# Kernel tuning notes

Hardware: AMD Instinct MI355X
Metric: run time of the kernel (lower is better)

The kernel has to match this reference:

```python
"""Hybrid decoder trunk: DEPTH layers, each with a gated parallel token-mixing sub-layer and a squared-ReLU MLP sub-layer.

Inputs:
  x         (BATCH, SEQ, D_MODEL) float32   residual stream
  mem       (BATCH, MEM_LEN, D_MODEL) float32  fixed memory tokens
  positions (BATCH, SEQ) int32              absolute token positions (rotary)
  + per-layer learned parameters stacked on a leading DEPTH axis.
Output: (BATCH, SEQ, D_MODEL) residual stream after DEPTH layers.

Per layer:
  h = RMSNorm(x)
  [q/k/v diff | MLA q-latent | MLA kv-latent + rope key | cross q | gate logits] = h @ W_in
  y_diff = DiffAttn(...) @ W_diff_o      (causal differential attention, 8 heads)
  y_mla  = MLA(...)      @ W_mla_o       (causal multi-head latent attention, 8 heads)
  y_mem  = CrossAttn(mem)@ W_cross_o     (4 heads into 256 memory tokens)
  x = x + (sig(g_diff)*y_diff + sig(g_mla)*y_mla + sig(g_mem)*y_mem) @ W_out
  x = x + relu(RMSNorm(x) @ W1)^2 @ W2
"""
import math
import jax, jax.numpy as jnp
from jax import lax
import numpy as np

D_MODEL = 1024
BATCH = 32
SEQ = 2048
DEPTH = 4

MEM_LEN = 256
ROPE_THETA = 10000.0
EPS = 1e-6
Q_BLOCK = 128
MAX_POS_OFFSET = 4096

DIFF_HEADS = 8
DIFF_HEAD_DIM = 64
DIFF_V_DIM = 2 * DIFF_HEAD_DIM
DIFF_QK_W = DIFF_HEADS * 2 * DIFF_HEAD_DIM
DIFF_V_W = DIFF_HEADS * DIFF_V_DIM

MLA_HEADS = 8
MLA_Q_LORA = 384
MLA_KV_LORA = 256
MLA_NOPE_DIM = 64
MLA_ROPE_DIM = 32
MLA_V_DIM = 64
MLA_QK_DIM = MLA_NOPE_DIM + MLA_ROPE_DIM
MLA_V_W = MLA_HEADS * MLA_V_DIM

CROSS_HEADS = 4
CROSS_HEAD_DIM = 128
CROSS_W = CROSS_HEADS * CROSS_HEAD_DIM

N_BRANCHES = 3
D_FF = 4 * D_MODEL

IN_SIZES = (DIFF_QK_W, DIFF_QK_W, DIFF_V_W, MLA_Q_LORA, MLA_KV_LORA + MLA_ROPE_DIM, CROSS_W, N_BRANCHES * D_MODEL)
IN_WIDTH = sum(IN_SIZES)


def rmsnorm(x, gain):
    xf = x.astype(jnp.float32)
    y = xf * lax.rsqrt(jnp.mean(xf * xf, axis=-1, keepdims=True) + EPS)
    return (y * gain.astype(jnp.float32)).astype(x.dtype)


def rotary_tables(positions, dim):
    inv_freq = ROPE_THETA ** (-jnp.arange(0, dim, 2, dtype=jnp.float32) / dim)
    ang = positions.astype(jnp.float32)[..., None] * inv_freq
    return jnp.cos(ang), jnp.sin(ang)


def rotary(x, cos, sin):
    xf = x.astype(jnp.float32)
    x1, x2 = jnp.split(xf, 2, axis=-1)
    return jnp.concatenate([x1 * cos - x2 * sin, x2 * cos + x1 * sin], axis=-1).astype(x.dtype)


def causal_block_attention(q, k, v, scale):
    """q,k: (B,S,H,M,Dk) with M softmax maps per head; v: (B,S,H,Dv).
    Returns (B,S,H,M,Dv): for each map m, softmax_causal(q_m k_m^T) v.
    Queries are swept in blocks of Q_BLOCK rows."""
    B, S, H, M, Dk = q.shape
    nb = S // Q_BLOCK
    qb = q.reshape(B, nb, Q_BLOCK, H, M, Dk).transpose(1, 0, 2, 3, 4, 5)
    key_pos = jnp.arange(S)

    def one_block(args):
        q_blk, blk = args
        s = jnp.einsum('bqhmd,bkhmd->bhmqk', q_blk, k).astype(jnp.float32) * scale
        q_pos = blk * Q_BLOCK + jnp.arange(Q_BLOCK)
        mask = key_pos[None, :] <= q_pos[:, None]
        s = jnp.where(mask, s, -jnp.inf)
        p = jax.nn.softmax(s, axis=-1).astype(v.dtype)
        return jnp.einsum('bhmqk,bkhd->bqhmd', p, v)

    out = lax.map(one_block, (qb, jnp.arange(nb)))
    return out.transpose(1, 0, 2, 3, 4, 5).reshape(B, S, H, M, v.shape[-1])


def diff_attention(q, k, v, q_gain, k_gain, lam_vecs, out_gain, cos, sin, layer_idx):
    B, S, _ = q.shape
    q = q.reshape(B, S, DIFF_HEADS, 2, DIFF_HEAD_DIM)
    k = k.reshape(B, S, DIFF_HEADS, 2, DIFF_HEAD_DIM)
    v = v.reshape(B, S, DIFF_HEADS, DIFF_V_DIM)
    c, s_ = cos[:, :, None, None, :], sin[:, :, None, None, :]
    q = rotary(rmsnorm(q, q_gain), c, s_)
    k = rotary(rmsnorm(k, k_gain), c, s_)
    o = causal_block_attention(q, k, v, DIFF_HEAD_DIM ** -0.5)
    lam_init = 0.8 - 0.6 * math.exp(-0.3 * layer_idx)
    lv = lam_vecs.astype(jnp.float32)
    lam = jnp.exp(jnp.sum(lv[0] * lv[1])) - jnp.exp(jnp.sum(lv[2] * lv[3])) + lam_init
    o = o[:, :, :, 0, :] - lam.astype(o.dtype) * o[:, :, :, 1, :]
    o = rmsnorm(o, out_gain) * (1.0 - lam_init)
    return o.reshape(B, S, DIFF_V_W)


def latent_attention(c_q, c_kv_kr, qa_gain, w_qb, kva_gain, w_kvb, q_gain, k_gain, cos, sin):
    B, S, _ = c_q.shape
    q = (rmsnorm(c_q, qa_gain) @ w_qb).reshape(B, S, MLA_HEADS, MLA_QK_DIM)
    q_nope, q_rope = jnp.split(q, [MLA_NOPE_DIM], axis=-1)
    q_rope = rotary(q_rope, cos[:, :, None, :], sin[:, :, None, :])
    c_kv, k_rope = jnp.split(c_kv_kr, [MLA_KV_LORA], axis=-1)
    kv = (rmsnorm(c_kv, kva_gain) @ w_kvb).reshape(B, S, MLA_HEADS, MLA_NOPE_DIM + MLA_V_DIM)
    k_nope, v = jnp.split(kv, [MLA_NOPE_DIM], axis=-1)
    k_rope = rotary(k_rope, cos, sin)
    k_rope = jnp.broadcast_to(k_rope[:, :, None, :], (B, S, MLA_HEADS, MLA_ROPE_DIM))
    q = rmsnorm(jnp.concatenate([q_nope, q_rope], axis=-1), q_gain)
    k = rmsnorm(jnp.concatenate([k_nope, k_rope], axis=-1), k_gain)
    o = causal_block_attention(q[:, :, :, None, :], k[:, :, :, None, :], v, MLA_QK_DIM ** -0.5)
    return o.reshape(B, S, MLA_V_W)


def memory_cross_attention(q, mem_n, w_mem_kv, q_gain, k_gain):
    B, S, _ = q.shape
    q = rmsnorm(q.reshape(B, S, CROSS_HEADS, CROSS_HEAD_DIM), q_gain)
    kv = (mem_n @ w_mem_kv).reshape(B, mem_n.shape[1], 2, CROSS_HEADS, CROSS_HEAD_DIM)
    k = rmsnorm(kv[:, :, 0], k_gain)
    v = kv[:, :, 1]
    s = jnp.einsum('bshd,bmhd->bhsm', q, k).astype(jnp.float32) * (CROSS_HEAD_DIM ** -0.5)
    p = jax.nn.softmax(s, axis=-1).astype(v.dtype)
    o = jnp.einsum('bhsm,bmhd->bshd', p, v)
    return o.reshape(B, S, CROSS_W)


def setup_inputs(seed: int = 0) -> dict:
    key = jax.random.key(seed)
    ks = iter(jax.random.split(key, 40))
    L = DEPTH

    def nrm(shape, fan_in, scale=1.0):
        return jax.random.normal(next(ks), shape, jnp.float32) * (scale * fan_in ** -0.5)

    def gain(shape):
        return 1.0 + 0.02 * jax.random.normal(next(ks), shape, jnp.float32)

    res_scale = (2 * DEPTH) ** -0.5
    x = jax.random.normal(next(ks), (BATCH, SEQ, D_MODEL), jnp.float32)
    mem = jax.random.normal(next(ks), (BATCH, MEM_LEN, D_MODEL), jnp.float32)
    offset = jax.random.randint(next(ks), (BATCH, 1), 0, MAX_POS_OFFSET, dtype=jnp.int32)
    positions = (offset + jnp.arange(SEQ, dtype=jnp.int32)[None, :]).astype(jnp.int32)
    return {
        "x": x,
        "mem": mem,
        "positions": positions,
        "g_mix": gain((L, D_MODEL)),
        "w_in": nrm((L, D_MODEL, IN_WIDTH), D_MODEL),
        "b_gate": 0.01 * jax.random.normal(next(ks), (L, N_BRANCHES * D_MODEL), jnp.float32),
        "diff_q_gain": gain((L, DIFF_HEAD_DIM)),
        "diff_k_gain": gain((L, DIFF_HEAD_DIM)),
        "diff_lambda": 0.1 * jax.random.normal(next(ks), (L, 4, DIFF_HEAD_DIM), jnp.float32),
        "diff_out_gain": gain((L, DIFF_V_DIM)),
        "w_diff_o": nrm((L, DIFF_V_W, D_MODEL), DIFF_V_W),
        "mla_qa_gain": gain((L, MLA_Q_LORA)),
        "w_mla_qb": nrm((L, MLA_Q_LORA, MLA_HEADS * MLA_QK_DIM), MLA_Q_LORA),
        "mla_kva_gain": gain((L, MLA_KV_LORA)),
        "w_mla_kvb": nrm((L, MLA_KV_LORA, MLA_HEADS * (MLA_NOPE_DIM + MLA_V_DIM)), MLA_KV_LORA),
        "mla_q_gain": gain((L, MLA_QK_DIM)),
        "mla_k_gain": gain((L, MLA_QK_DIM)),
        "w_mla_o": nrm((L, MLA_V_W, D_MODEL), MLA_V_W),
        "mem_gain": gain((L, D_MODEL)),
        "w_mem_kv": nrm((L, D_MODEL, 2 * CROSS_W), D_MODEL),
        "cross_q_gain": gain((L, CROSS_HEAD_DIM)),
        "cross_k_gain": gain((L, CROSS_HEAD_DIM)),
        "w_cross_o": nrm((L, CROSS_W, D_MODEL), CROSS_W),
        "w_out": nrm((L, D_MODEL, D_MODEL), D_MODEL, res_scale),
        "g_mlp": gain((L, D_MODEL)),
        "w_mlp1": nrm((L, D_MODEL, D_FF), D_MODEL),
        "w_mlp2": nrm((L, D_FF, D_MODEL), D_FF, res_scale),
    }


def reference(x, mem, positions, g_mix, w_in, b_gate, diff_q_gain, diff_k_gain, diff_lambda,
              diff_out_gain, w_diff_o, mla_qa_gain, w_mla_qb, mla_kva_gain, w_mla_kvb,
              mla_q_gain, mla_k_gain, w_mla_o, mem_gain, w_mem_kv, cross_q_gain, cross_k_gain,
              w_cross_o, w_out, g_mlp, w_mlp1, w_mlp2):
    B, S, D = x.shape
    cos_d, sin_d = rotary_tables(positions, DIFF_HEAD_DIM)
    cos_r, sin_r = rotary_tables(positions, MLA_ROPE_DIM)
    split_idx = np.cumsum(IN_SIZES)[:-1].tolist()

    for l in range(DEPTH):
        h = rmsnorm(x, g_mix[l])
        dq, dk, dv, c_q, c_kv_kr, xq, gate_logits = jnp.split(h @ w_in[l], split_idx, axis=-1)

        y_diff = diff_attention(dq, dk, dv, diff_q_gain[l], diff_k_gain[l], diff_lambda[l],
                                diff_out_gain[l], cos_d, sin_d, l) @ w_diff_o[l]
        y_mla = latent_attention(c_q, c_kv_kr, mla_qa_gain[l], w_mla_qb[l], mla_kva_gain[l],
                                 w_mla_kvb[l], mla_q_gain[l], mla_k_gain[l], cos_r, sin_r) @ w_mla_o[l]
        mem_n = rmsnorm(mem, mem_gain[l])
        y_mem = memory_cross_attention(xq, mem_n, w_mem_kv[l], cross_q_gain[l], cross_k_gain[l]) @ w_cross_o[l]

        gates = jax.nn.sigmoid((gate_logits + b_gate[l]).reshape(B, S, N_BRANCHES, D))
        merged = gates[:, :, 0] * y_diff + gates[:, :, 1] * y_mla + gates[:, :, 2] * y_mem
        x = x + merged @ w_out[l]

        u = rmsnorm(x, g_mlp[l]) @ w_mlp1[l]
        x = x + jnp.square(jax.nn.relu(u)) @ w_mlp2[l]
    return x
```

## Files before the change

kernel.hip:

```cpp
#include <hip/hip_runtime.h>
#include <hip/hip_cooperative_groups.h>
#include <stdint.h>
#include <stdio.h>
namespace cg = cooperative_groups;

typedef unsigned short bf16_t;
using bf16x8 = __attribute__((ext_vector_type(8))) short;
using f32x16 = __attribute__((ext_vector_type(16))) float;
typedef unsigned u4 __attribute__((ext_vector_type(4)));
typedef unsigned u2 __attribute__((ext_vector_type(2)));
typedef float f4 __attribute__((ext_vector_type(4)));
#define DI __device__ __forceinline__
#define MFMA(a, b, c) __builtin_amdgcn_mfma_f32_32x32x16_bf16((a), (b), (c), 0, 0, 0)

constexpr int T = 65536, DM = 1024, NB = 32, SEQ = 2048, NL = 4, MEML = 256, MEMR = NB * MEML;
constexpr int NTHR = 512;
constexpr int DUP_K = -1;
constexpr float EPSV = 1e-6f;
constexpr int WIN_N = 7424;
constexpr int WIN_GATE0 = 4352;

constexpr size_t MiB = 1024ull * 1024ull;
constexpr size_t OFF_XB = 0;
constexpr size_t OFF_QD = OFF_XB + 128 * MiB;
constexpr size_t OFF_KD = OFF_QD + 128 * MiB;
constexpr size_t OFF_VDT = OFF_KD + 128 * MiB;
constexpr size_t OFF_CQ = OFF_VDT + 128 * MiB;
constexpr size_t OFF_CKV = OFF_CQ + 48 * MiB;
constexpr size_t OFF_KR = OFF_CKV + 32 * MiB;
constexpr size_t OFF_XQ = OFF_KR + 8 * MiB;
constexpr size_t OFF_QM = OFF_XQ + 64 * MiB;
constexpr size_t OFF_KM = OFF_QM + 96 * MiB;
constexpr size_t OFF_VMT = OFF_KM + 96 * MiB;
constexpr size_t OFF_MEMB = OFF_VMT + 64 * MiB;
constexpr size_t OFF_KC = OFF_MEMB + 16 * MiB;
constexpr size_t OFF_VCT = OFF_KC + 8 * MiB;
constexpr size_t OFF_SSQX = OFF_VCT + 8 * MiB;
constexpr size_t OFF_SSQCQ = OFF_SSQX + 2 * MiB;
constexpr size_t OFF_SSQCKV = OFF_SSQCQ + 1 * MiB;
constexpr size_t OFF_SSQMEM = OFF_SSQCKV + 1 * MiB;
constexpr size_t OFF_W = OFF_SSQMEM + 1 * MiB;
constexpr size_t OFF_U = OFF_QD;
constexpr size_t W_IN = 0;
constexpr size_t W_MEM = W_IN + (size_t)WIN_N * 1024;
constexpr size_t W_QB = W_MEM + 1024 * 1024;
constexpr size_t W_KVB = W_QB + 1024 * 384;
constexpr size_t W_DO = W_KVB + 1024 * 256;
constexpr size_t W_MO = W_DO + 1024 * 1024;
constexpr size_t W_CO = W_MO + 1024 * 768;
constexpr size_t W_OUT = W_CO + 1024 * 512;
constexpr size_t W_1 = W_OUT + 1024 * 1024;
constexpr size_t W_2 = W_1 + 4096 * 1024;
constexpr size_t W_END = W_2 + 4096 * 1024;
constexpr size_t WS_NEED = OFF_W + W_END * 2;

constexpr int LDS_ROW = 144;
constexpr int CS_LD = 132;
constexpr int CS_BYTES = 256 * CS_LD * 4;
constexpr int RS_OFF = 2 * 512 * LDS_ROW;
constexpr int LDS_BYTES = RS_OFF + 1024;

__constant__ float INVF64[32] = {1.000000000e+00f,7.498942614e-01f,5.623413324e-01f,4.216965139e-01f,3.162277639e-01f,2.371373773e-01f,1.778279394e-01f,1.333521307e-01f,1.000000015e-01f,7.498941571e-02f,5.623413250e-02f,4.216965288e-02f,3.162277490e-02f,2.371373773e-02f,1.778279431e-02f,1.333521493e-02f,9.999999776e-03f,7.498941850e-03f,5.623413250e-03f,4.216964822e-03f,3.162277630e-03f,2.371373586e-03f,1.778279431e-03f,1.333521446e-03f,1.000000047e-03f,7.498942432e-04f,5.623413017e-04f,4.216965172e-04f,3.162277571e-04f,2.371373703e-04f,1.778279402e-04f,1.333521504e-04f};
__constant__ float INVF32[16] = {1.000000000e+00f,5.623413324e-01f,3.162277639e-01f,1.778279394e-01f,1.000000015e-01f,5.623413250e-02f,3.162277490e-02f,1.778279431e-02f,9.999999776e-03f,5.623413250e-03f,3.162277630e-03f,1.778279431e-03f,1.000000047e-03f,5.623413017e-04f,3.162277571e-04f,1.778279402e-04f};

struct Params {
  const float* in[27];
  float* out;
  char* ws;
  int ph_lo, ph_hi;
  int dupk, per;
};

typedef __bf16 bf2_t __attribute__((ext_vector_type(2)));
typedef float fl2_t __attribute__((ext_vector_type(2)));
DI unsigned pack2(float a, float b) { fl2_t f = {a, b}; bf2_t r = __builtin_convertvector(f, bf2_t); return __builtin_bit_cast(unsigned, r); }
DI u4 pack8(const float* v) { u4 u; u.x = pack2(v[0], v[1]); u.y = pack2(v[2], v[3]); u.z = pack2(v[4], v[5]); u.w = pack2(v[6], v[7]); return u; }
DI int ltid() { int t = threadIdx.x; asm volatile("" : "+v"(t)); return t; }
DI int crow(int i, int h) { return (i & 3) + 8 * (i >> 2) + 4 * h; }
DI void rot_cs(int pos, float invf, float& c, float& s) {
  const float ang = (float)pos * invf;
  double rev = (double)ang * 0.15915494309189535;
  rev -= floor(rev);
  const float rf = (float)rev;
  c = __builtin_amdgcn_cosf(rf);
  s = __builtin_amdgcn_sinf(rf);
}
DI void load8(const float* Cs, int r, int q, float* v) {
  const f4 a = *(const f4*)(Cs + r * CS_LD + q * 8);
  const f4 b = *(const f4*)(Cs + r * CS_LD + q * 8 + 4);
  v[0] = a.x; v[1] = a.y; v[2] = a.z; v[3] = a.w; v[4] = b.x; v[5] = b.y; v[6] = b.z; v[7] = b.w;
}

template <int MI, int NI, int WGN, bool FDB>
DI void gemm_mainloop(const bf16_t* __restrict__ A, int lda, const bf16_t* __restrict__ B, int ldb, int K, f32x16 (&acc)[MI][NI], char* smem) {
  constexpr int BM = (8 / WGN) * MI * 32, BN = WGN * NI * 32;
  constexpr int ASZ = BM * 64, STAGE = (BM + BN) * 64;
  constexpr int NGA = BM / 128, NGB = BN / 128, NLD = NGA + NGB;
  static_assert(4 * STAGE <= RS_OFF, "ring");
  const int tid = ltid(), lane = tid & 63, wave = tid >> 6, l31 = lane & 31, h = lane >> 5;
  const int wu = __builtin_amdgcn_readfirstlane(wave);
  const int wm = wave / WGN, wn = wave % WGN;
  const int lrow = lane >> 2, lchk = (lane & 3) ^ ((lane >> 4) & 3);
  const bf16_t* ga = A + (size_t)(wu * NGA * 16 + lrow) * lda + lchk * 8;
  const bf16_t* gb = B + (size_t)(wu * NGB * 16 + lrow) * ldb + lchk * 8;
#pragma unroll
  for (int mi = 0; mi < MI; ++mi)
#pragma unroll
    for (int ni = 0; ni < NI; ++ni)
#pragma unroll
      for (int i = 0; i < 16; ++i) acc[mi][ni][i] = 0.f;
  auto issue = [&](int j) {
    char* st = smem + (j & 3) * STAGE;
    const int k0 = j * 32;
#pragma unroll
    for (int i = 0; i < NGA; ++i)
      __builtin_amdgcn_global_load_lds((const unsigned*)(ga + (size_t)(i * 16) * lda + k0), (unsigned*)(st + (wu * NGA + i) * 1024), 16, 0, 0);
#pragma unroll
    for (int i = 0; i < NGB; ++i)
      __builtin_amdgcn_global_load_lds((const unsigned*)(gb + (size_t)(i * 16) * ldb + k0), (unsigned*)(st + ASZ + (wu * NGB + i) * 1024), 16, 0, 0);
  };
  asm volatile("s_waitcnt vmcnt(0)" ::: "memory");
  __syncthreads();
  const int nk = K >> 5;
  issue(0); issue(1); issue(2);
  const int sw = (l31 >> 2) & 3;
  const int oa = (wm * MI * 32 + l31) * 64, ob = ASZ + (wn * NI * 32 + l31) * 64;
  const int c0 = ((0 + h) ^ sw) * 16, c1 = ((2 + h) ^ sw) * 16;
#pragma unroll 1
  for (int j = 0; j < nk; ++j) {
    if (j + 2 < nk) asm volatile("s_waitcnt vmcnt(%0)" ::"n"(2 * NLD) : "memory");
    else if (j + 1 < nk) asm volatile("s_waitcnt vmcnt(%0)" ::"n"(NLD) : "memory");
    else asm volatile("s_waitcnt vmcnt(0)" ::: "memory");
    asm volatile("s_waitcnt lgkmcnt(0)" ::: "memory");
    __builtin_amdgcn_s_barrier();
    if (j + 3 < nk) issue(j + 3);
    const char* st = smem + (j & 3) * STAGE;
    const char* pa = st + oa;
    const char* pb = st + ob;
    bf16x8 fa0[MI], fb0[NI], fa1[MI], fb1[NI];
#pragma unroll
    for (int mi = 0; mi < MI; ++mi) fa0[mi] = *(const bf16x8*)(pa + mi * 2048 + c0);
#pragma unroll
    for (int ni = 0; ni < NI; ++ni) fb0[ni] = *(const bf16x8*)(pb + ni * 2048 + c0);
    if (FDB) {
#pragma unroll
      for (int mi = 0; mi < MI; ++mi) fa1[mi] = *(const bf16x8*)(pa + mi * 2048 + c1);
#pragma unroll
      for (int ni = 0; ni < NI; ++ni) fb1[ni] = *(const bf16x8*)(pb + ni * 2048 + c1);
    }
#pragma unroll
    for (int mi = 0; mi < MI; ++mi)
#pragma unroll
      for (int ni = 0; ni < NI; ++ni) acc[mi][ni] = MFMA(fa0[mi], fb0[ni], acc[mi][ni]);
    __builtin_amdgcn_sched_barrier(0);
    if (!FDB) {
#pragma unroll
      for (int mi = 0; mi < MI; ++mi) fa1[mi] = *(const bf16x8*)(pa + mi * 2048 + c1);
#pragma unroll
      for (int ni = 0; ni < NI; ++ni) fb1[ni] = *(const bf16x8*)(pb + ni * 2048 + c1);
    }
#pragma unroll
    for (int mi = 0; mi < MI; ++mi)
#pragma unroll
      for (int ni = 0; ni < NI; ++ni) acc[mi][ni] = MFMA(fa1[mi], fb1[ni], acc[mi][ni]);
    __builtin_amdgcn_sched_barrier(0);
  }
  asm volatile("s_waitcnt lgkmcnt(0)" ::: "memory");
  __builtin_amdgcn_s_barrier();
}

DI void fill_rs(float* rs, const float* ssq, int nparts, int pstride, int row0, float invK) {
  const int t = ltid();
  if (t < 256) {
    float r = 1.f;
    if (ssq) {
      float s = 0.f;
      for (int p = 0; p < nparts; ++p) s += ssq[(size_t)p * pstride + row0 + t];
      r = rsqrtf(s * invK + EPSV);
    }
    rs[t] = r;
  }
}

enum { EP_HEADROT = 0, EP_VT, EP_PLAIN, EP_KROPE, EP_NORM128, EP_QB, EP_KVB, EP_RES, EP_MLP1 };

struct Tile {
  int epi, row0, cb;
  bf16_t* dst; int ldd;
  const float* gain;
  float* ssq_out;
  const float* xsrc;
  float oscale;
};

DI void map_regular(int it, int bid, int NCB, int& rb, int& CB) {
  const int xcd = bid & 7, slot = bid >> 3;
  const int c = xcd * NCB + it;
  const int cgrp = c >> 5, rgrp = c & 31;
  rb = rgrp * 8 + (slot >> 2);
  CB = cgrp * 4 + (slot & 3);
}

template <int DK, int DV, int NM, bool CAUSAL>
DI void attn_block(const bf16_t* __restrict__ Q, int ldq, const bf16_t* __restrict__ Kg, int ldk, const bf16_t* __restrict__ Vt, int ldv,
                   int nkt, int q0, bf16_t* O, int ldo, float sc, float lam, const float* og, float omul, char* smem) {
  constexpr int KW = NM * DK, KS = (KW + 8) * 2, KCH = KW / 8;
  constexpr int KBYTES = 64 * KS, VBYTES = DV * LDS_ROW, STAGE = KBYTES + VBYTES;
  constexpr int NKC = 64 * KCH, NKL = (NKC + NTHR - 1) / NTHR;
  constexpr int NVC = DV * 8, NVL = NVC / NTHR;
  static_assert(NVC % NTHR == 0, "v chunks");
  static_assert(2 * STAGE <= CS_BYTES, "lds");
  constexpr int NKC16 = DK / 16, NDVB = DV / 32;
  const int tid = ltid(), lane = tid & 63, wave = tid >> 6, h = lane >> 5, l31 = lane & 31;
  const int wq = (NM == 2) ? (wave & 3) : wave;
  const int mymap = (NM == 2) ? (wave >> 2) : 0;
  const int q0w = q0 + wq * 32;

  bf16x8 qf[NKC16];
  {
    const bf16_t* qp = Q + (size_t)(wq * 32 + l31) * ldq + mymap * DK + h * 8;
#pragma unroll
    for (int kc = 0; kc < NKC16; ++kc) qf[kc] = *(const bf16x8*)(qp + kc * 16);
  }
  f32x16 o[NDVB];
#pragma unroll
  for (int d = 0; d < NDVB; ++d)
#pragma unroll
    for (int i = 0; i < 16; ++i) o[d][i] = 0.f;
  f32x16 lacc;
#pragma unroll
  for (int i = 0; i < 16; ++i) lacc[i] = 0.f;
  u4 onesu; onesu.x = onesu.y = onesu.z = onesu.w = 0x3F803F80u;
  const bf16x8 ones = __builtin_bit_cast(bf16x8, onesu);

  u4 rk[NKL], rv[NVL];
  auto gload = [&](int kt) {
#pragma unroll
    for (int i = 0; i < NKL; ++i) {
      const int c = tid + i * NTHR;
      if (NKC % NTHR == 0 || c < NKC) {
        const int r = c / KCH, cc = c % KCH;
        rk[i] = *(const u4*)(Kg + (size_t)(kt * 64 + r) * ldk + cc * 8);
      }
    }
#pragma unroll
    for (int i = 0; i < NVL; ++i) {
      const int c = tid + i * NTHR;
      const int r = c >> 3, cc = c & 7;
      rv[i] = *(const u4*)(Vt + (size_t)r * ldv + kt * 64 + cc * 8);
    }
  };
  auto swrite = [&](int s) {
    char* base = smem + s * STAGE;
#pragma unroll
    for (int i = 0; i < NKL; ++i) {
      const int c = tid + i * NTHR;
      if (NKC % NTHR == 0 || c < NKC) {
        const int r = c / KCH, cc = c % KCH;
        *(u4*)(base + r * KS + cc * 16) = rk[i];
      }
    }
#pragma unroll
    for (int i = 0; i < NVL; ++i) {
      const int c = tid + i * NTHR;
      const int r = c >> 3, cc = c & 7;
      *(u4*)(base + KBYTES + r * LDS_ROW + cc * 16) = rv[i];
    }
  };

  __syncthreads();
  gload(0);
  swrite(0);
  __syncthreads();
  for (int kt = 0; kt < nkt; ++kt) {
    const bool more = (kt + 1 < nkt);
    if (more) gload(kt + 1);
    const bool skip = CAUSAL && (kt * 64 > q0w + 31);
    if (!skip) {
      const char* base = smem + (kt & 1) * STAGE;
      f32x16 s[2];
#pragma unroll
      for (int sb = 0; sb < 2; ++sb) {
#pragma unroll
        for (int i = 0; i < 16; ++i) s[sb][i] = 0.f;
        const char* pk = base + (sb * 32 + l31) * KS + (mymap * DK + h * 8) * 2;
#pragma unroll
        for (int kc = 0; kc < NKC16; ++kc) {
          const bf16x8 a = *(const bf16x8*)(pk + kc * 32);
          s[sb] = MFMA(a, qf[kc], s[sb]);
        }
        __builtin_amdgcn_sched_barrier(0);
      }
      const bool need_mask = CAUSAL && (kt * 64 + 63 > q0w);
#pragma unroll
      for (int sb = 0; sb < 2; ++sb)
#pragma unroll
        for (int i = 0; i < 16; ++i) {
          float pz = __builtin_amdgcn_exp2f(s[sb][i]);
          if (need_mask) {
            const int key = kt * 64 + sb * 32 + crow(i, h);
            if (key > q0w + l31) pz = 0.f;
          }
          s[sb][i] = pz;
        }
      const char* pv = base + KBYTES + l31 * LDS_ROW + h * 16;
#pragma unroll
      for (int ks = 0; ks < 4; ++ks) {
        u4 pu;
        pu.x = pack2(s[ks >> 1][(ks & 1) * 8 + 0], s[ks >> 1][(ks & 1) * 8 + 1]);
        pu.y = pack2(s[ks >> 1][(ks & 1) * 8 + 2], s[ks >> 1][(ks & 1) * 8 + 3]);
        pu.z = pack2(s[ks >> 1][(ks & 1) * 8 + 4], s[ks >> 1][(ks & 1) * 8 + 5]);
        pu.w = pack2(s[ks >> 1][(ks & 1) * 8 + 6], s[ks >> 1][(ks & 1) * 8 + 7]);
        const bf16x8 pf = __builtin_bit_cast(bf16x8, pu);
        lacc = MFMA(ones, pf, lacc);
#pragma unroll
        for (int d = 0; d < NDVB; ++d) {
          const u4 au = *(const u4*)(pv + d * 32 * LDS_ROW + ks * 32);
          o[d] = MFMA(__builtin_bit_cast(bf16x8, au), pf, o[d]);
        }
        __builtin_amdgcn_sched_barrier(0);
      }
    }
    if (more) swrite((kt + 1) & 1);
    __syncthreads();
  }
  const float l_tot = lacc[0];
  const float inv = 1.f / l_tot;
#pragma unroll
  for (int d = 0; d < NDVB; ++d)
#pragma unroll
    for (int i = 0; i < 16; ++i) o[d][i] *= inv;

  float rn_out = 1.f;
  if (NM == 2) {
    float* buf = (float*)smem;
    if (wave >= 4) {
#pragma unroll
      for (int d = 0; d < NDVB; ++d)
#pragma unroll
        for (int i = 0; i < 16; ++i) buf[(d * 16 + i) * 256 + (wave & 3) * 64 + lane] = o[d][i];
    }
    __syncthreads();
    if (wave < 4) {
      float ss = 0.f;
#pragma unroll
      for (int d = 0; d < NDVB; ++d) {
#pragma unroll
        for (int i = 0; i < 16; ++i) {
          const float v = o[d][i] - lam * buf[(d * 16 + i) * 256 + wave * 64 + lane];
          o[d][i] = v;
          ss += v * v;
        }
        __builtin_amdgcn_sched_barrier(0);
      }
      ss += __shfl_xor(ss, 32);
      rn_out = rsqrtf(ss * (1.f / DV) + EPSV) * omul;
    }
  }
  if (NM == 1 || wave < 4) {
    bf16_t* op = O + (size_t)(wq * 32 + l31) * ldo + 4 * h;
#pragma unroll
    for (int d = 0; d < NDVB; ++d)
#pragma unroll
      for (int g = 0; g < 4; ++g) {
        f4 gg = {1.f, 1.f, 1.f, 1.f};
        if (NM == 2) gg = *(const f4*)(og + d * 32 + 8 * g + 4 * h);
        u2 u;
        u.x = pack2(o[d][4 * g + 0] * rn_out * gg.x, o[d][4 * g + 1] * rn_out * gg.y);
        u.y = pack2(o[d][4 * g + 2] * rn_out * gg.z, o[d][4 * g + 3] * rn_out * gg.w);
        *(u2*)(op + d * 32 + 8 * g) = u;
      }
  }
}

DI void prep_tile(const float* __restrict__ src, int N, const float* __restrict__ gain, bf16_t* __restrict__ dst, int Kp, int nmode, int kmode, int kt, int nt, char* smem) {
  float* tile = (float*)smem;
  const int tid = ltid();
  __syncthreads();
  {
    const int n = tid & 63;
    const int np = nt * 64 + n;
    int ns = np; bool nv = true;
    if (nmode == 1) {
      if (np < 3712) ns = np;
      else if (np < 3840) { ns = np; nv = (np < 3744); }
      else if (np < 4352) ns = np - 96;
      else ns = np - 96;
    } else if (nmode == 2) {
      const int hh = np >> 7, j = np & 127;
      nv = j < 96; ns = hh * 96 + j;
    }
#pragma unroll
    for (int j = 0; j < 8; ++j) {
      const int kk = (tid >> 6) + 8 * j;
      const int kp = kt * 64 + kk;
      int ks = kp; bool kv = true;
      if (kmode == 1) { const int hh = kp / 96, jj = kp % 96; kv = jj < 64; ks = hh * 64 + jj; }
      float v = 0.f;
      if (nv && kv) { v = src[(size_t)ks * N + ns]; if (gain) v *= gain[ks]; }
      tile[n * 65 + kk] = v;
    }
  }
  __syncthreads();
  {
    const int n = tid >> 3, kc = tid & 7;
    float v[8];
#pragma unroll
    for (int e = 0; e < 8; ++e) v[e] = tile[n * 65 + kc * 8 + e];
    *(u4*)(dst + (size_t)(nt * 64 + n) * Kp + kt * 64 + kc * 8) = pack8(v);
  }
}

DI void prep_item(const Params& p, int l, int it, char* smem) {
  bf16_t* W = (bf16_t*)(p.ws + OFF_W);
  const float* src; const float* gain = nullptr; bf16_t* dst; int N, Kp, nmode = 0, kmode = 0, nkt, loc;
  if (it < 1856)      { loc = it;        src = p.in[4] + (size_t)l * 1024 * 7328; N = 7328; gain = p.in[3] + l * 1024; dst = W + W_IN; Kp = 1024; nmode = 1; nkt = 16; }
  else if (it < 2112) { loc = it - 1856; src = p.in[19] + (size_t)l * 1024 * 1024; N = 1024; gain = p.in[18] + l * 1024; dst = W + W_MEM; Kp = 1024; nkt = 16; }
  else if (it < 2208) { loc = it - 2112; src = p.in[12] + (size_t)l * 384 * 768; N = 768; gain = p.in[11] + l * 384; dst = W + W_QB; Kp = 384; nmode = 2; nkt = 6; }
  else if (it < 2272) { loc = it - 2208; src = p.in[14] + (size_t)l * 256 * 1024; N = 1024; gain = p.in[13] + l * 256; dst = W + W_KVB; Kp = 256; nkt = 4; }
  else if (it < 2528) { loc = it - 2272; src = p.in[10] + (size_t)l * 1024 * 1024; N = 1024; dst = W + W_DO; Kp = 1024; nkt = 16; }
  else if (it < 2720) { loc = it - 2528; src = p.in[17] + (size_t)l * 512 * 1024; N = 1024; dst = W + W_MO; Kp = 768; kmode = 1; nkt = 12; }
  else if (it < 2848) { loc = it - 2720; src = p.in[22] + (size_t)l * 512 * 1024; N = 1024; dst = W + W_CO; Kp = 512; nkt = 8; }
  else if (it < 3104) { loc = it - 2848; src = p.in[23] + (size_t)l * 1024 * 1024; N = 1024; dst = W + W_OUT; Kp = 1024; nkt = 16; }
  else if (it < 4128) { loc = it - 3104; src = p.in[25] + (size_t)l * 1024 * 4096; N = 4096; gain = p.in[24] + l * 1024; dst = W + W_1; Kp = 1024; nkt = 16; }
  else                { loc = it - 4128; src = p.in[26] + (size_t)l * 4096 * 1024; N = 1024; dst = W + W_2; Kp = 4096; nkt = 64; }
  prep_tile(src, N, gain, dst, Kp, nmode, kmode, loc % nkt, loc / nkt, smem);
}
DI void prep_range(const Params& p, int l, int lo, int hi, char* smem) {
  for (int it = lo + blockIdx.x; it < hi; it += gridDim.x) prep_item(p, l, it, smem);
}

DI void phase_init(const Params& p) {
  const int tid_ = ltid(); const int lane = tid_ & 63, gw = blockIdx.x * 8 + (tid_ >> 6), GW = gridDim.x * 8;
  bf16_t* XB = (bf16_t*)(p.ws + OFF_XB); bf16_t* MB = (bf16_t*)(p.ws + OFF_MEMB);
  float* SX = (float*)(p.ws + OFF_SSQX); float* SM = (float*)(p.ws + OFF_SSQMEM);
  for (int r = gw; r < T + MEMR; r += GW) {
    const bool isx = r < T;
    const float* src = isx ? p.in[0] + (size_t)r * 1024 : p.in[1] + (size_t)(r - T) * 1024;
    bf16_t* dst = isx ? XB + (size_t)r * 1024 : MB + (size_t)(r - T) * 1024;
    float ss = 0.f;
#pragma unroll
    for (int j = 0; j < 4; ++j) {
      const f4 v = *(const f4*)(src + j * 256 + lane * 4);
      ss += v.x * v.x + v.y * v.y + v.z * v.z + v.w * v.w;
      u2 u; u.x = pack2(v.x, v.y); u.y = pack2(v.z, v.w);
      *(u2*)(dst + j * 256 + lane * 4) = u;
    }
#pragma unroll
    for (int m = 32; m >= 1; m >>= 1) ss += __shfl_xor(ss, m);
    if (isx) { if (lane < 8) SX[(size_t)lane * T + r] = (lane == 0) ? ss : 0.f; }
    else if (lane == 0) SM[r - T] = ss;
  }
}

DI void run_epilogue(const Params& p, const Tile& t, char* smem) {
  float* Cs = (float*)smem;
  float* rs = (float*)(smem + RS_OFF);
  const int tid = ltid();
  const int q = tid & 15, rsub = tid >> 4;
  const int* pos = (const int*)p.in[2];
  if (t.epi == EP_VT) {
    const int c = tid >> 2, rq = tid & 3;
#pragma unroll
    for (int j = 0; j < 8; ++j) {
      float v[8];
#pragma unroll
      for (int e = 0; e < 8; ++e) { const int r = rq * 64 + j * 8 + e; v[e] = Cs[r * CS_LD + c] * rs[r]; }
      bf16_t* d16 = t.dst + (size_t)c * t.ldd + rq * 64 + (j >> 1) * 16;
      u2 lo, hi; lo.x = pack2(v[0], v[1]); lo.y = pack2(v[2], v[3]); hi.x = pack2(v[4], v[5]); hi.y = pack2(v[6], v[7]);
      *(u2*)(d16 + ((j & 1) ? 4 : 0)) = lo;
      *(u2*)(d16 + ((j & 1) ? 12 : 8)) = hi;
    }
    return;
  }
#pragma unroll 1
  for (int pass = 0; pass < 8; ++pass) {
    const int r = rsub + 32 * pass;
    const int row = t.row0 + r;
    float v[8];
    load8(Cs, r, q, v);
    const float rsv = rs[r];
#pragma unroll
    for (int e = 0; e < 8; ++e) v[e] *= rsv;
    switch (t.epi) {
      case EP_HEADROT: {
        float ss = 0.f;
#pragma unroll
        for (int e = 0; e < 8; ++e) ss += v[e] * v[e];
        ss += __shfl_xor(ss, 1); ss += __shfl_xor(ss, 2); ss += __shfl_xor(ss, 4);
        const float rn = rsqrtf(ss * (1.f / 64) + EPSV);
        const int pp = q & 7; const bool first = pp < 4; const int i0 = (pp & 3) * 8;
        const int ps = pos[row];
        float ov[8];
#pragma unroll
        for (int e = 0; e < 8; ++e) {
          const float y = v[e] * rn * t.gain[pp * 8 + e];
          const float yp = __shfl_xor(y, 4);
          float c, s; rot_cs(ps, INVF64[i0 + e], c, s);
          ov[e] = (first ? (y * c - yp * s) : (y * c + yp * s)) * t.oscale;
        }
        *(u4*)(t.dst + (size_t)row * t.ldd + t.cb * 128 + q * 8) = pack8(ov);
      } break;
      case EP_PLAIN: {
        float ss = 0.f;
#pragma unroll
        for (int e = 0; e < 8; ++e) ss += v[e] * v[e];
        ss += __shfl_xor(ss, 1); ss += __shfl_xor(ss, 2); ss += __shfl_xor(ss, 4); ss += __shfl_xor(ss, 8);
        *(u4*)(t.dst + (size_t)row * t.ldd + t.cb * 128 + q * 8) = pack8(v);
        if (q == 0) t.ssq_out[row] = ss;
      } break;
      case EP_KROPE: {
        const bool first = (q & 2) == 0; const int i0 = (q & 1) * 8;
        const int ps = pos[row];
        float ov[8];
#pragma unroll
        for (int e = 0; e < 8; ++e) {
          const float yp = __shfl_xor(v[e], 2);
          float c, s; rot_cs(ps, INVF32[i0 + e], c, s);
          ov[e] = first ? (v[e] * c - yp * s) : (v[e] * c + yp * s);
        }
        if (q < 4) {
          float* kr = (float*)(p.ws + OFF_KR) + (size_t)row * 32 + q * 8;
          *(f4*)kr = f4{ov[0], ov[1], ov[2], ov[3]};
          *(f4*)(kr + 4) = f4{ov[4], ov[5], ov[6], ov[7]};
        }
      } break;
      case EP_NORM128: {
        float ss = 0.f;
#pragma unroll
        for (int e = 0; e < 8; ++e) ss += v[e] * v[e];
        ss += __shfl_xor(ss, 1); ss += __shfl_xor(ss, 2); ss += __shfl_xor(ss, 4); ss += __shfl_xor(ss, 8);
        const float rn = rsqrtf(ss * (1.f / 128) + EPSV);
#pragma unroll
        for (int e = 0; e < 8; ++e) v[e] *= rn * t.oscale * t.gain[q * 8 + e];
        *(u4*)(t.dst + (size_t)row * t.ldd + t.cb * 128 + q * 8) = pack8(v);
      } break;
      case EP_QB: {
        const bool isr = (q >= 8 && q < 12);
        const bool first = (q & 2) == 0; const int i0 = (q & 1) * 8;
        const int ps = pos[row];
        float ss = 0.f;
#pragma unroll
        for (int e = 0; e < 8; ++e) {
          const float yp = __shfl_xor(v[e], 2);
          float c, s; rot_cs(ps, INVF32[i0 + e], c, s);
          const float rv = first ? (v[e] * c - yp * s) : (v[e] * c + yp * s);
          v[e] = isr ? rv : v[e];
          ss += v[e] * v[e];
        }
        ss += __shfl_xor(ss, 1); ss += __shfl_xor(ss, 2); ss += __shfl_xor(ss, 4); ss += __shfl_xor(ss, 8);
        const float rn = rsqrtf(ss * (1.f / 96) + EPSV);
        if (q < 12) {
#pragma unroll
          for (int e = 0; e < 8; ++e) v[e] *= rn * t.oscale * t.gain[q * 8 + e];
          *(u4*)(t.dst + (size_t)row * 768 + t.cb * 96 + q * 8) = pack8(v);
        }
      } break;
      case EP_KVB: {
        if (q >= 8) {
          if (q < 12) {
            const float* kr = (const float*)(p.ws + OFF_KR) + (size_t)row * 32 + (q - 8) * 8;
            const f4 a = *(const f4*)kr, b = *(const f4*)(kr + 4);
            v[0] = a.x; v[1] = a.y; v[2] = a.z; v[3] = a.w; v[4] = b.x; v[5] = b.y; v[6] = b.z; v[7] = b.w;
          } else {
#pragma unroll
            for (int e = 0; e < 8; ++e) v[e] = 0.f;
          }
        }
        float ss = 0.f;
#pragma unroll
        for (int e = 0; e < 8; ++e) ss += v[e] * v[e];
        ss += __shfl_xor(ss, 1); ss += __shfl_xor(ss, 2); ss += __shfl_xor(ss, 4); ss += __shfl_xor(ss, 8);
        const float rn = rsqrtf(ss * (1.f / 96) + EPSV);
        if (q < 12) {
#pragma unroll
          for (int e = 0; e < 8; ++e) v[e] *= rn * t.oscale * t.gain[q * 8 + e];
          *(u4*)(t.dst + (size_t)row * 768 + t.cb * 96 + q * 8) = pack8(v);
        }
      } break;
      case EP_RES: {
        const float* xs = t.xsrc + (size_t)row * 1024 + t.cb * 128 + q * 8;
        const f4 a = *(const f4*)xs, b = *(const f4*)(xs + 4);
        v[0] += a.x; v[1] += a.y; v[2] += a.z; v[3] += a.w; v[4] += b.x; v[5] += b.y; v[6] += b.z; v[7] += b.w;
        float ss = 0.f;
#pragma unroll
        for (int e = 0; e < 8; ++e) ss += v[e] * v[e];
        ss += __shfl_xor(ss, 1); ss += __shfl_xor(ss, 2); ss += __shfl_xor(ss, 4); ss += __shfl_xor(ss, 8);
        float* xo = p.out + (size_t)row * 1024 + t.cb * 128 + q * 8;
        *(f4*)xo = f4{v[0], v[1], v[2], v[3]};
        *(f4*)(xo + 4) = f4{v[4], v[5], v[6], v[7]};
        *(u4*)(t.dst + (size_t)row * 1024 + t.cb * 128 + q * 8) = pack8(v);
        if (q == 0) t.ssq_out[row] = ss;
      } break;
      case EP_MLP1: {
#pragma unroll
        for (int e = 0; e < 8; ++e) { const float u = fmaxf(v[e], 0.f); v[e] = u * u; }
        *(u4*)(t.dst + (size_t)row * t.ldd + t.cb * 128 + q * 8) = pack8(v);
      } break;
      default: break;
    }
  }
  if (t.epi == EP_KVB) {
    bf16_t* VMT = (bf16_t*)(p.ws + OFF_VMT);
    const int c = tid >> 3, r8 = tid & 7;
    const int b = t.row0 >> 11, s0 = t.row0 & 2047;
    bf16_t* d = VMT + ((size_t)(b * 512 + t.cb * 64 + c)) * SEQ + s0 + r8 * 32;
#pragma unroll
    for (int j = 0; j < 4; ++j) {
      float v[8];
#pragma unroll
      for (int e = 0; e < 8; ++e) { const int r = r8 * 32 + j * 8 + e; v[e] = Cs[r * CS_LD + 64 + c] * rs[r]; }
      bf16_t* d16 = d + (j >> 1) * 16;
      u2 lo, hi; lo.x = pack2(v[0], v[1]); lo.y = pack2(v[2], v[3]); hi.x = pack2(v[4], v[5]); hi.y = pack2(v[6], v[7]);
      *(u2*)(d16 + ((j & 1) ? 4 : 0)) = lo;
      *(u2*)(d16 + ((j & 1) ? 12 : 8)) = hi;
    }
  }
}

__global__ void __launch_bounds__(NTHR) mega_fwd(Params p) {
  __shared__ __attribute__((aligned(16))) char smem[LDS_BYTES];
  cg::grid_group grid = cg::this_grid();
  const int G = gridDim.x, bid = blockIdx.x;
  for (int ph = p.ph_lo; ph < p.ph_hi; ++ph) {
      char* ws = p.ws; asm volatile("" : "+s"(ws));
    bf16_t* XB = (bf16_t*)(ws + OFF_XB);   bf16_t* QD = (bf16_t*)(ws + OFF_QD);   bf16_t* KD = (bf16_t*)(ws + OFF_KD);
    bf16_t* VDT = (bf16_t*)(ws + OFF_VDT); bf16_t* CQ = (bf16_t*)(ws + OFF_CQ);   bf16_t* CKV = (bf16_t*)(ws + OFF_CKV);
    bf16_t* XQ = (bf16_t*)(ws + OFF_XQ);   bf16_t* QM = (bf16_t*)(ws + OFF_QM);   bf16_t* KM = (bf16_t*)(ws + OFF_KM);
// ... 281 lines not shown
```

Measured before the change: 21.16 ms.

## Stream attention K/V tiles via direct global-to-LDS loads with 4-stage pipeline

Replaces the register-staged double-buffered K/V loading in the attention block with global_load_lds direct copies into a 4-stage ring of LDS buffers, issued three tiles ahead and synchronized with explicit vmcnt waits and barriers. The LDS layout changes from padded rows to XOR-swizzled fixed-stride rows to avoid bank conflicts, and the read addresses are updated to match. This aims to hide global load latency and remove the VGPR round-trip and ds_write cost. It uses more LDS, relies on hand-placed waitcnt counts that must match the number of issued loads per wave, and assumes K width fits in 16 chunks.

```diff
diff --git a/kernel.hip b/kernel.hip
--- a/kernel.hip
+++ b/kernel.hip
@@ -204,12 +204,11 @@
 template <int DK, int DV, int NM, bool CAUSAL>
 DI void attn_block(const bf16_t* __restrict__ Q, int ldq, const bf16_t* __restrict__ Kg, int ldk, const bf16_t* __restrict__ Vt, int ldv,
                    int nkt, int q0, bf16_t* O, int ldo, float sc, float lam, const float* og, float omul, char* smem) {
-  constexpr int KW = NM * DK, KS = (KW + 8) * 2, KCH = KW / 8;
-  constexpr int KBYTES = 64 * KS, VBYTES = DV * LDS_ROW, STAGE = KBYTES + VBYTES;
-  constexpr int NKC = 64 * KCH, NKL = (NKC + NTHR - 1) / NTHR;
-  constexpr int NVC = DV * 8, NVL = NVC / NTHR;
-  static_assert(NVC % NTHR == 0, "v chunks");
-  static_assert(2 * STAGE <= CS_BYTES, "lds");
+  constexpr int KW = NM * DK, KCHV = KW / 8;
+  constexpr int KBYTES = 64 * 256, VBYTES = DV * 128, STAGE = KBYTES + VBYTES;
+  constexpr int NVI = DV / 64;
+  constexpr int NLD = 2 + NVI;
+  static_assert(KCHV <= 16 && 4 * STAGE <= RS_OFF, "lds");
   constexpr int NKC16 = DK / 16, NDVB = DV / 32;
   const int tid = ltid(), lane = tid & 63, wave = tid >> 6, h = lane >> 5, l31 = lane & 31;
   const int wq = (NM == 2) ? (wave & 3) : wave;
@@ -221,6 +220,8 @@
     const bf16_t* qp = Q + (size_t)(wq * 32 + l31) * ldq + mymap * DK + h * 8;
 #pragma unroll
     for (int kc = 0; kc < NKC16; ++kc) qf[kc] = *(const bf16x8*)(qp + kc * 16);
+#pragma unroll
+    for (int kc = 0; kc < NKC16; ++kc) asm volatile("" : "+v"(qf[kc]));
   }
   f32x16 o[NDVB];
 #pragma unroll
@@ -233,60 +234,49 @@
   u4 onesu; onesu.x = onesu.y = onesu.z = onesu.w = 0x3F803F80u;
   const bf16x8 ones = __builtin_bit_cast(bf16x8, onesu);
 
-  u4 rk[NKL], rv[NVL];
-  auto gload = [&](int kt) {
-#pragma unroll
-    for (int i = 0; i < NKL; ++i) {
-      const int c = tid + i * NTHR;
-      if (NKC % NTHR == 0 || c < NKC) {
-        const int r = c / KCH, cc = c % KCH;
-        rk[i] = *(const u4*)(Kg + (size_t)(kt * 64 + r) * ldk + cc * 8);
-      }
-    }
-#pragma unroll
-    for (int i = 0; i < NVL; ++i) {
-      const int c = tid + i * NTHR;
-      const int r = c >> 3, cc = c & 7;
-      rv[i] = *(const u4*)(Vt + (size_t)r * ldv + kt * 64 + cc * 8);
+  const int wu = __builtin_amdgcn_readfirstlane(wave);
+  const int krow = lane >> 4, kslot = lane & 15;
+  const int vrow = lane >> 3, vslot = lane & 7;
+  auto issue = [&](int kt) {
+    char* st = smem + (kt & 3) * STAGE;
+#pragma unroll
+    for (int i = 0; i < 2; ++i) {
+      const int r = (wu * 2 + i) * 4 + krow;
+      const int c = kslot ^ (r & 15);
+      if (KCHV == 16 || c < KCHV)
+        __builtin_amdgcn_global_load_lds((const unsigned*)(Kg + (size_t)(kt * 64 + r) * ldk + c * 8), (unsigned*)(st + (wu * 2 + i) * 1024), 16, 0, 0);
+    }
+#pragma unroll
+    for (int i = 0; i < NVI; ++i) {
+      const int d = (wu * NVI + i) * 8 + vrow;
+      const int c = vslot ^ ((d >> 1) & 7);
+      __builtin_amdgcn_global_load_lds((const unsigned*)(Vt + (size_t)d * ldv + kt * 64 + c * 8), (unsigned*)(st + KBYTES + (wu * NVI + i) * 1024), 16, 0, 0);
     }
   };
-  auto swrite = [&](int s) {
-    char* base = smem + s * STAGE;
-#pragma unroll
-    for (int i = 0; i < NKL; ++i) {
-      const int c = tid + i * NTHR;
-      if (NKC % NTHR == 0 || c < NKC) {
-        const int r = c / KCH, cc = c % KCH;
-        *(u4*)(base + r * KS + cc * 16) = rk[i];
-      }
-    }
-#pragma unroll
-    for (int i = 0; i < NVL; ++i) {
-      const int c = tid + i * NTHR;
-      const int r = c >> 3, cc = c & 7;
-      *(u4*)(base + KBYTES + r * LDS_ROW + cc * 16) = rv[i];
-    }
-  };
-
+  asm volatile("s_waitcnt vmcnt(0)" ::: "memory");
   __syncthreads();
-  gload(0);
-  swrite(0);
-  __syncthreads();
+  if (0 < nkt) issue(0);
+  if (1 < nkt) issue(1);
+  if (2 < nkt) issue(2);
   for (int kt = 0; kt < nkt; ++kt) {
-    const bool more = (kt + 1 < nkt);
-    if (more) gload(kt + 1);
+    if (kt + 2 < nkt) asm volatile("s_waitcnt vmcnt(%0)" ::"n"(2 * NLD) : "memory");
+    else if (kt + 1 < nkt) asm volatile("s_waitcnt vmcnt(%0)" ::"n"(NLD) : "memory");
+    else asm volatile("s_waitcnt vmcnt(0)" ::: "memory");
+    asm volatile("s_waitcnt lgkmcnt(0)" ::: "memory");
+    __builtin_amdgcn_s_barrier();
+    if (kt + 3 < nkt) issue(kt + 3);
     const bool skip = CAUSAL && (kt * 64 > q0w + 31);
     if (!skip) {
-      const char* base = smem + (kt & 1) * STAGE;
+      const char* base = smem + (kt & 3) * STAGE;
       f32x16 s[2];
 #pragma unroll
       for (int sb = 0; sb < 2; ++sb) {
 #pragma unroll
         for (int i = 0; i < 16; ++i) s[sb][i] = 0.f;
-        const char* pk = base + (sb * 32 + l31) * KS + (mymap * DK + h * 8) * 2;
+        const char* pk = base + (sb * 32 + l31) * 256;
 #pragma unroll
         for (int kc = 0; kc < NKC16; ++kc) {
-          const bf16x8 a = *(const bf16x8*)(pk + kc * 32);
+          const bf16x8 a = *(const bf16x8*)(pk + (((mymap * (DK / 8) + kc * 2 + h) ^ (l31 & 15)) * 16));
           s[sb] = MFMA(a, qf[kc], s[sb]);
         }
         __builtin_amdgcn_sched_barrier(0);
@@ -303,7 +293,8 @@
           }
           s[sb][i] = pz;
         }
-      const char* pv = base + KBYTES + l31 * LDS_ROW + h * 16;
+      const char* pv = base + KBYTES + l31 * 128;
+      const int vsw = (l31 >> 1) & 7;
 #pragma unroll
       for (int ks = 0; ks < 4; ++ks) {
         u4 pu;
@@ -315,15 +306,15 @@
         lacc = MFMA(ones, pf, lacc);
 #pragma unroll
         for (int d = 0; d < NDVB; ++d) {
-          const u4 au = *(const u4*)(pv + d * 32 * LDS_ROW + ks * 32);
+          const u4 au = *(const u4*)(pv + d * 32 * 128 + (((ks * 2 + h) ^ vsw) * 16));
           o[d] = MFMA(__builtin_bit_cast(bf16x8, au), pf, o[d]);
         }
         __builtin_amdgcn_sched_barrier(0);
       }
     }
-    if (more) swrite((kt + 1) & 1);
-    __syncthreads();
-  }
+  }
+  asm volatile("s_waitcnt lgkmcnt(0)" ::: "memory");
+  __builtin_amdgcn_s_barrier();
   const float l_tot = lacc[0];
   const float inv = 1.f / l_tot;
 #pragma unroll
```

Result: no change. 20.88 ms (-1.3%).
